# Kernel tuning notes

Hardware: AMD Instinct MI355X
Metric: run time of the kernel (lower is better)

The kernel has to match this reference:

```python
"""Two-layer YOCO-style hybrid decoder trunk: one RG-LRU (Griffin) layer followed by one
stick-breaking-attention layer that reads a single shared K/V computed from the residual
stream after the RG-LRU layer. Each layer has macaron half-step SwiGLU FFNs, sandwich RMSNorm
around every sub-layer, and a 4-head cross-attention into 256 memory tokens that shares the
layer's combined input / output projections with the main token mixer.

Inputs:  x (BATCH, SEQ, D_MODEL), mem (BATCH, 256, D_MODEL), plus parameters.
Output:  (BATCH, SEQ, D_MODEL).
"""
import math
import jax, jax.numpy as jnp
from jax import lax

D_MODEL = 1024
BATCH = 2
SEQ = 16384
DEPTH = 2

N_A = DEPTH // 2
N_B = DEPTH - N_A

HEAD_DIM = 64
MIX_W = D_MODEL
MEM_HEADS = 4
MEM_W = MEM_HEADS * HEAD_DIM
REC_W = MIX_W - MEM_W
REC_BLOCKS = REC_W // HEAD_DIM
SB_W = MIX_W - MEM_W
SB_HEADS = SB_W // HEAD_DIM
N_MEM = 256
CONV_W = 4
LRU_C = 8.0
D_FF = 2816
Q_BLOCK = 128
EPS = 1e-6


def rms_norm(x, g):
    xf = x.astype(jnp.float32)
    y = xf * lax.rsqrt(jnp.mean(xf * xf, axis=-1, keepdims=True) + EPS)
    return (y * g.astype(jnp.float32)).astype(x.dtype)


def swiglu(h, w_gate, w_up, w_down):
    return (jax.nn.silu(h @ w_gate) * (h @ w_up)) @ w_down


def causal_depthwise_conv(x, w, b):
    c = x.shape[-1]
    y = lax.conv_general_dilated(
        x, w[:, None, :].astype(x.dtype), window_strides=(1,),
        padding=[(CONV_W - 1, 0)], dimension_numbers=("NWC", "WIO", "NWC"),
        feature_group_count=c)
    return y + b


def rg_lru(xc, gate_w, gate_b, lam):
    bsz, s, _ = xc.shape
    xf = xc.astype(jnp.float32)
    xb = xf.reshape(bsz, s, REC_BLOCKS, HEAD_DIM)
    gates = jnp.einsum("bsnc,gncd->gbsnd", xb, gate_w.astype(jnp.float32))
    gates = gates.reshape(2, bsz, s, REC_W) + gate_b.astype(jnp.float32)[:, None, None, :]
    r = jax.nn.sigmoid(gates[0])
    i = jax.nn.sigmoid(gates[1])
    log_a = -LRU_C * r * jax.nn.softplus(-lam.astype(jnp.float32))
    a = jnp.exp(log_a)
    b = jnp.sqrt(-jnp.expm1(2.0 * log_a)) * (i * xf)

    def combine(c1, c2):
        a1, b1 = c1
        a2, b2 = c2
        return a1 * a2, a2 * b1 + b2

    _, h = lax.associative_scan(combine, (a, b), axis=1)
    return h.astype(xc.dtype)


def stick_breaking_attention(q, k, v):
    dtype = q.dtype
    q = q.astype(jnp.float32) * (1.0 / math.sqrt(HEAD_DIM))
    k = k.astype(jnp.float32)
    v = v.astype(jnp.float32)
    bsz, nh, s, dh = q.shape
    n_blk = s // Q_BLOCK
    ar = jnp.arange(Q_BLOCK)

    def q_block(qb):
        q_blk = lax.dynamic_slice_in_dim(q, qb * Q_BLOCK, Q_BLOCK, axis=2)
        t_idx = qb * Q_BLOCK + ar

        def body(i, carry):
            acc, log_rest = carry
            kb = qb - i
            k_blk = lax.dynamic_slice_in_dim(k, kb * Q_BLOCK, Q_BLOCK, axis=2)
            v_blk = lax.dynamic_slice_in_dim(v, kb * Q_BLOCK, Q_BLOCK, axis=2)
            z = jnp.einsum("bhqd,bhkd->bhqk", q_blk, k_blk)
            causal = (kb * Q_BLOCK + ar)[None, :] < t_idx[:, None]
            log_1mb = jnp.where(causal, jax.nn.log_sigmoid(-z), 0.0)
            suffix = lax.cumsum(log_1mb, axis=3, reverse=True) - log_1mb
            log_w = jax.nn.log_sigmoid(z) + suffix + log_rest[..., None]
            w = jnp.where(causal, jnp.exp(log_w), 0.0)
            acc = acc + jnp.einsum("bhqk,bhkd->bhqd", w, v_blk)
            log_rest = log_rest + jnp.sum(log_1mb, axis=3)
            return acc, log_rest

        init = (jnp.zeros((bsz, nh, Q_BLOCK, dh), jnp.float32),
                jnp.zeros((bsz, nh, Q_BLOCK), jnp.float32))
        acc, _ = lax.fori_loop(0, qb + 1, body, init)
        return acc

    out = lax.map(q_block, jnp.arange(n_blk))
    out = out.transpose(1, 0, 3, 2, 4).reshape(bsz, s, nh * dh)
    return out.astype(dtype)


def memory_attention(q_mem, mem_n, w_mem_kv):
    bsz, s, _ = q_mem.shape
    q = q_mem.reshape(bsz, s, MEM_HEADS, HEAD_DIM).astype(jnp.float32)
    kv = (mem_n @ w_mem_kv).reshape(bsz, N_MEM, 2, MEM_HEADS, HEAD_DIM).astype(jnp.float32)
    scores = jnp.einsum("bshd,bmhd->bhsm", q, kv[:, :, 0]) * (1.0 / math.sqrt(HEAD_DIM))
    p = jax.nn.softmax(scores, axis=-1)
    out = jnp.einsum("bhsm,bmhd->bshd", p, kv[:, :, 1])
    return out.reshape(bsz, s, MEM_W).astype(q_mem.dtype)


def setup_inputs(seed: int = 0) -> dict:
    key = jax.random.key(seed)
    ks = jax.random.split(key, 20)
    nrm = jax.random.normal
    d = D_MODEL
    x = nrm(ks[0], (BATCH, SEQ, d), jnp.float32)
    mem = nrm(ks[1], (BATCH, N_MEM, d), jnp.float32)
    ffn_w_gate = nrm(ks[2], (DEPTH, 2, d, D_FF), jnp.float32) * d ** -0.5
    ffn_w_up = nrm(ks[3], (DEPTH, 2, d, D_FF), jnp.float32) * d ** -0.5
    ffn_w_down = nrm(ks[4], (DEPTH, 2, D_FF, d), jnp.float32) * D_FF ** -0.5
    norm_g = 1.0 + 0.1 * nrm(ks[5], (DEPTH, 6, d), jnp.float32)
    mem_norm_g = 1.0 + 0.1 * nrm(ks[6], (DEPTH, d), jnp.float32)
    w_mem_kv = nrm(ks[7], (DEPTH, d, 2 * MEM_W), jnp.float32) * d ** -0.5
    w_mix_out = nrm(ks[8], (DEPTH, MIX_W, d), jnp.float32) * MIX_W ** -0.5
    a_w_in = nrm(ks[9], (N_A, d, 2 * REC_W + MEM_W), jnp.float32) * d ** -0.5
    a_conv_w = nrm(ks[10], (N_A, CONV_W, REC_W), jnp.float32) * CONV_W ** -0.5
    a_conv_b = 0.01 * nrm(ks[11], (N_A, REC_W), jnp.float32)
    a_gate_w = nrm(ks[12], (N_A, 2, REC_BLOCKS, HEAD_DIM, HEAD_DIM), jnp.float32) * HEAD_DIM ** -0.5
    a_gate_b = 0.01 * nrm(ks[13], (N_A, 2, REC_W), jnp.float32)
    u = jax.random.uniform(ks[14], (N_A, REC_W), jnp.float32, minval=0.9, maxval=0.999)
    p = u ** (1.0 / LRU_C)
    a_lambda = jnp.log(p) - jnp.log1p(-p)
    b_w_in = nrm(ks[15], (N_B, d, SB_W + MEM_W), jnp.float32) * d ** -0.5
    kv_norm_g = 1.0 + 0.1 * nrm(ks[16], (d,), jnp.float32)
    w_kv_shared = nrm(ks[17], (d, 2 * SB_W), jnp.float32) * d ** -0.5
    return {"x": x, "mem": mem, "ffn_w_gate": ffn_w_gate, "ffn_w_up": ffn_w_up,
            "ffn_w_down": ffn_w_down, "norm_g": norm_g, "mem_norm_g": mem_norm_g,
            "w_mem_kv": w_mem_kv, "w_mix_out": w_mix_out, "a_w_in": a_w_in,
            "a_conv_w": a_conv_w, "a_conv_b": a_conv_b, "a_gate_w": a_gate_w,
            "a_gate_b": a_gate_b, "a_lambda": a_lambda, "b_w_in": b_w_in,
            "kv_norm_g": kv_norm_g, "w_kv_shared": w_kv_shared}


def reference(x, mem, ffn_w_gate, ffn_w_up, ffn_w_down, norm_g, mem_norm_g, w_mem_kv,
              w_mix_out, a_w_in, a_conv_w, a_conv_b, a_gate_w, a_gate_b, a_lambda,
              b_w_in, kv_norm_g, w_kv_shared):
    bsz, s, _ = x.shape
    k_sh = v_sh = None
    for layer in range(DEPTH):
        g = norm_g[layer]
        if layer == N_A:
            kv = (rms_norm(x, kv_norm_g) @ w_kv_shared).reshape(bsz, s, 2, SB_HEADS, HEAD_DIM)
            k_sh = kv[:, :, 0].transpose(0, 2, 1, 3)
            v_sh = kv[:, :, 1].transpose(0, 2, 1, 3)
        f = swiglu(rms_norm(x, g[0]), ffn_w_gate[layer, 0], ffn_w_up[layer, 0], ffn_w_down[layer, 0])
        x = x + 0.5 * rms_norm(f, g[1])
        hn = rms_norm(x, g[2])
        mem_n = rms_norm(mem, mem_norm_g[layer])
        if layer < N_A:
            proj = hn @ a_w_in[layer]
            x_rec = proj[..., :REC_W]
            x_gate = proj[..., REC_W:2 * REC_W]
            q_mem = proj[..., 2 * REC_W:]
            xc = causal_depthwise_conv(x_rec, a_conv_w[layer], a_conv_b[layer])
            h_rec = rg_lru(xc, a_gate_w[layer], a_gate_b[layer], a_lambda[layer])
            y_main = jax.nn.gelu(x_gate) * h_rec
        else:
            proj = hn @ b_w_in[layer - N_A]
            q_sb = proj[..., :SB_W].reshape(bsz, s, SB_HEADS, HEAD_DIM).transpose(0, 2, 1, 3)
            q_mem = proj[..., SB_W:]
            y_main = stick_breaking_attention(q_sb, k_sh, v_sh)
        y_mem = memory_attention(q_mem, mem_n, w_mem_kv[layer])
        mix = jnp.concatenate([y_main, y_mem], axis=-1) @ w_mix_out[layer]
        x = x + rms_norm(mix, g[3])
        f = swiglu(rms_norm(x, g[4]), ffn_w_gate[layer, 1], ffn_w_up[layer, 1], ffn_w_down[layer, 1])
        x = x + 0.5 * rms_norm(f, g[5])
    return x
```

## Files before the change

### kernel.hip

```cpp
#include <hip/hip_runtime.h>
#include <hip/hip_cooperative_groups.h>
#include <cstdio>
#include <cstdint>
namespace cg = cooperative_groups;

typedef __bf16 mk_bf16x2_t __attribute__((ext_vector_type(2)));
typedef float mk_f32x2_t __attribute__((ext_vector_type(2)));
__device__ __forceinline__ unsigned pk2(float a, float b) { mk_f32x2_t v = {a, b}; mk_bf16x2_t r = __builtin_convertvector(v, mk_bf16x2_t); return __builtin_bit_cast(unsigned, r); }

namespace pg8 {
#define PG8_LAS __attribute__((address_space(3)))
typedef unsigned short bf16_t;
typedef short bf16x8 __attribute__((ext_vector_type(8)));
typedef float f32x4 __attribute__((ext_vector_type(4)));
typedef unsigned u32x4 __attribute__((ext_vector_type(4)));
constexpr int BM = 256, BK = 64, HALF = 128, HTB = HALF * BK * 2  , STAGE_BYTES = 8 * HTB, NXCD = 8, WGM = 8;

__host__ __device__ __forceinline__ int lds_byte(int r, int c) { const int st = (r >> 4) * 2 + (c >> 5), rr = r & 15, cc = c & 31, ob = rr * 64 + cc * 2; return st * 1024 + (ob ^ (((ob >> 9) & 1) << 5)); }
__host__ __device__ __forceinline__ void stage_rc(int b, int& R, int& C) { const int st = b / 1024, sb = b % 1024, swz = sb ^ (((sb >> 9) & 1) << 5); R = (st >> 1) * 16 + swz / 64; C = (st & 1) * 32 + (swz % 64) / 2; }
__host__ __device__ __forceinline__ int perm32(int rho) { const int n = rho >> 4, i = rho & 15; return 8 * (i >> 2) + 4 * n + (i & 3); }

struct Unit { int pm, pn; };
struct Gemm { const bf16_t* A; const bf16_t* Bt; int M, N, K; };

struct StaticOrder {
    int nM, nN, nwg, G, c;
    __host__ __device__ void init(int M, int N, int G_, int c_) { nM = M / BM; nN = N / BM; nwg = nM * nN; G = G_; c = c_; }
    __host__ __device__ bool next(int i, Unit& u) const {
        const long L = (long)i * G + c; if (L >= nwg) return false;
        int wgid = (int)L; { const int q = nwg / NXCD, r = nwg % NXCD, xcd = wgid % NXCD, off = wgid / NXCD; wgid = (xcd < r ? xcd * (q + 1) : r * (q + 1) + (xcd - r) * q) + off; }
        const int nig = WGM * nN, gid = wgid / nig, fm = gid * WGM, gsz = (nM - fm) < WGM ? (nM - fm) : WGM;
        u.pm = fm + ((wgid % nig) % gsz); u.pn = (wgid % nig) / gsz; return true;
    }
    __device__ __forceinline__ void a_ready(const Unit&) const {}
    __device__ __forceinline__ void done(const Unit&) const {}
};

struct RsOrder : StaticOrder {
    const float* rs; PG8_LAS unsigned char* rsl; mutable int k;
    __device__ __forceinline__ void a_ready(const Unit& u) const {
        if (rs) { if ((threadIdx.x >> 6) == 0) __builtin_amdgcn_global_load_lds((const unsigned*)(rs + 256 * u.pm + 4 * (threadIdx.x & 63)), (PG8_LAS unsigned*)(rsl + (k & 1) * 1024), 16, 0, 0); ++k; }
    }
};
struct EpiBf16S {
    static constexpr bool PERM = true, AFTER_DRAIN = false;
    bf16_t* O; int ldc; float scale; int scale_from_pn; const float* rs; int rs_mode; const PG8_LAS float* rsl;
    __device__ __forceinline__ void operator()(const f32x4 (&acc)[2][2][4][2], const Unit& u, int wr, int wc, int fr, int fq) const {
        const float s = (u.pn >= scale_from_pn) ? scale : 1.0f;
        int fr_ = fr, fq_ = fq; asm volatile("" : "+v"(fr_), "+v"(fq_));
        const int row0 = u.pm * BM + wr * 64 + fr_, col0 = u.pn * BM + wc * 32 + 8 * fq_;
        f32x4 c0[2], c1[2];
#pragma unroll
        for (int bj = 0; bj < 2; ++bj) { c0[bj] = (f32x4){s, s, s, s}; c1[bj] = c0[bj];
            if (rs_mode == 2) { c0[bj] = *(const f32x4*)(rs + col0 + bj * HALF) * s; c1[bj] = *(const f32x4*)(rs + col0 + bj * HALF + 4) * s; } }
#pragma unroll
        for (int ai = 0; ai < 2; ++ai)
#pragma unroll
            for (int m = 0; m < 4; ++m) { const int row = row0 + ai * HALF + m * 16; bf16_t* rowp = O + (size_t)row * ldc + col0;
                const float sr = (rs_mode == 1) ? rsl[ai * HALF + wr * 64 + m * 16 + fr_] : 1.0f;
#pragma unroll
                for (int bj = 0; bj < 2; ++bj) { const f32x4 v0 = acc[ai][bj][m][0] * (c0[bj] * sr), v1 = acc[ai][bj][m][1] * (c1[bj] * sr);
                    u32x4 w; w.x = pk2(v0[0], v0[1]); w.y = pk2(v0[2], v0[3]); w.z = pk2(v1[0], v1[1]); w.w = pk2(v1[2], v1[3]);
                    *(u32x4*)(rowp + bj * HALF) = w; } }
    }
};
struct EpiSwiGLU {
    static constexpr bool PERM = true, AFTER_DRAIN = false;
    bf16_t* O; int ldc; const PG8_LAS float* rsl;
    __device__ __forceinline__ void operator()(const f32x4 (&acc)[2][2][4][2], const Unit& u, int wr, int wc, int fr, int fq) const {
        int fr_ = fr, fq_ = fq; asm volatile("" : "+v"(fr_), "+v"(fq_));
        const int row0 = u.pm * BM + wr * 64 + fr_, col0 = u.pn * HALF + wc * 32 + 8 * fq_;
#pragma unroll
        for (int ai = 0; ai < 2; ++ai)
#pragma unroll
            for (int m = 0; m < 4; ++m) { const int row = row0 + ai * HALF + m * 16; bf16_t* rowp = O + (size_t)row * ldc + col0;
                const float sr = rsl[ai * HALF + wr * 64 + m * 16 + fr_];
                float h[8];
#pragma unroll
                for (int n = 0; n < 2; ++n)
#pragma unroll
                    for (int j = 0; j < 4; ++j) { const float g = acc[ai][0][m][n][j] * sr, up = acc[ai][1][m][n][j] * sr;
                        h[4 * n + j] = g * __builtin_amdgcn_rcpf(1.0f + __builtin_amdgcn_exp2f(-1.44269504f * g)) * up; }
                u32x4 w; w.x = pk2(h[0], h[1]); w.y = pk2(h[2], h[3]); w.z = pk2(h[4], h[5]); w.w = pk2(h[6], h[7]);
                *(u32x4*)rowp = w; }
    }
};

struct EpiU {
    static constexpr bool PERM = true, AFTER_DRAIN = false;
    bf16_t* O; int ldc; float scale; int scale_from_pn; int mode; const float* rs; int rs_mode; PG8_LAS unsigned char* rsl; mutable int k;
    __device__ __forceinline__ void operator()(const f32x4 (&acc)[2][2][4][2], const Unit& u, int wr, int wc, int fr, int fq) const {
        const PG8_LAS float* slot = (const PG8_LAS float*)(rsl + (k & 1) * 1024); if (rs_mode == 1) ++k;
        if (mode == 0) { EpiBf16S e{O, ldc, scale, scale_from_pn, rs, rs_mode, slot}; e(acc, u, wr, wc, fr, fq); }
        else { EpiSwiGLU e{O, ldc, slot}; e(acc, u, wr, wc, fr, fq); }
    }
};
template <class Epi, class Sched, bool ALIGN_EPI, bool SP2, int KC>
__device__ __forceinline__ void gemm_phase(PG8_LAS unsigned char* lds, const Gemm g, const Sched& S, const Epi& E) {
    const int tid = threadIdx.x, wid = __builtin_amdgcn_readfirstlane(tid >> 6), lane = tid & 63, wr = wid >> 2, wc = wid & 3, fr = lane & 15, fq = lane >> 4;
    constexpr int K = KC, nt = K / BK;
    unsigned voffA[2], voffB[2];
#pragma unroll
    for (int i = 0; i < 2; ++i) { int R, C; stage_rc(tid * 16 + i * 8192, R, C); const int Rb = Epi::PERM ? ((R & ~31) + perm32(R & 31)) : R;
        voffA[i] = (unsigned)(R * K + C) * 2u; voffB[i] = (unsigned)(Rb * K + C) * 2u; }
    const size_t kstep = (size_t)(BK * 2);
    const size_t hstep = (size_t)HALF * K * 2;
    const size_t tstep = 2 * hstep;
    const unsigned ldsw = (unsigned)wid * 1024u;
    const int aoff = lds_byte(wr * 64 + fr, fq * 8), boff = lds_byte(wc * 32 + fr, fq * 8);
#define PG8_SA(b, h) (((b) * 2 + (h)) * HTB)
#define PG8_SB(b, h) ((4 + (b) * 2 + (h)) * HTB)
#define PG8_STAGE(bufoff, gbase, voff) do { _Pragma("unroll") for (int _i = 0; _i < 2; ++_i) \
        __builtin_amdgcn_global_load_lds((const unsigned*)((const char*)(gbase) + (voff)[_i]), (PG8_LAS unsigned*)(lds + (bufoff) + ldsw + _i * 8192), 16, 0, 0); } while (0)
#define PG8_LDA(dst, b, h) do { _Pragma("unroll") for (int m = 0; m < 4; ++m) _Pragma("unroll") for (int k = 0; k < 2; ++k) dst[m][k] = *(const PG8_LAS bf16x8*)(lds + PG8_SA(b, h) + aoff + m * 2048 + k * 1024); } while (0)
#define PG8_LDB(dst, b, h) do { _Pragma("unroll") for (int n = 0; n < 2; ++n) _Pragma("unroll") for (int k = 0; k < 2; ++k) dst[n][k] = *(const PG8_LAS bf16x8*)(lds + PG8_SB(b, h) + boff + n * 2048 + k * 1024); } while (0)
#define PG8_MMA(ai, bj, At, Bt) do { __builtin_amdgcn_s_setprio(1); _Pragma("unroll") for (int m = 0; m < 4; ++m) _Pragma("unroll") for (int n = 0; n < 2; ++n) _Pragma("unroll") for (int k = 0; k < 2; ++k) \
        acc[ai][bj][m][n] = __builtin_amdgcn_mfma_f32_16x16x32_bf16(Bt[n][k], At[m][k], acc[ai][bj][m][n], 0, 0, 0); __builtin_amdgcn_s_setprio(0); } while (0)
#define PG8_WAIT_V(n) asm volatile("s_waitcnt vmcnt(" #n ")" ::: "memory")
#define PG8_WAIT_L(n) asm volatile("s_waitcnt lgkmcnt(" #n ")" ::: "memory")
#define PG8_BAR __builtin_amdgcn_s_barrier()
#define PG8_SCHED __builtin_amdgcn_sched_barrier(0)
    Unit cur, nxt; int ui = 0;
    if (!S.next(0, cur)) return;
    f32x4 acc[2][2][4][2];
#pragma unroll
    for (int a = 0; a < 2; ++a)
#pragma unroll
// ... 95 lines not shown
typedef short bf16x8 __attribute__((ext_vector_type(8)));

constexpr int NB = 2, SEQ = 16384, M = NB * SEQ, D = 1024, FF = 2816, RW = 768, MW = 256, NMEM = 256, NH = 12, PROJ_LD = 2 * RW + MW;
constexpr int TC = 128, NCHUNK = SEQ / TC, NBLK = 12;
constexpr float EPS = 1e-6f, QSCALE = 0.18033688f  , LOG2E = 1.44269504f;
#ifndef DUP_MISC
#define DUP_MISC 1
#endif
#ifndef ROWS_R
#define ROWS_R 4
#endif
#ifndef DUP_PRO
#define DUP_PRO DUP_MISC
#endif
#ifndef DUP_SA
#define DUP_SA DUP_MISC
#endif
#ifndef DUP_SC
#define DUP_SC DUP_MISC
#endif
#ifndef DUP_MA
#define DUP_MA DUP_MISC
#endif
#ifndef DUP_SB
#define DUP_SB DUP_MISC
#endif
#ifndef DUP_SYNC
#define DUP_SYNC 1
#endif
#ifndef DUP_GEMM
#define DUP_GEMM 1
#endif
constexpr int NWAVES = 8, NTHR = 512;
constexpr int LDS_BYTES = 131072 + 1024 + 2048;

constexpr size_t MiB = 1u << 20;
constexpr size_t SZ_WGU = (size_t)2 * FF * D * 2, SZ_WD = (size_t)D * FF * 2;
constexpr size_t WS_WGU = 1 * MiB, WS_WD = WS_WGU + 4 * SZ_WGU, WS_WAIN = WS_WD + 4 * SZ_WD, WS_WBIN = WS_WAIN + (size_t)PROJ_LD * D * 2,
                 WS_WKV = WS_WBIN + (size_t)D * D * 2, WS_WMIX = WS_WKV + (size_t)2 * RW * D * 2, WS_Z = WS_WMIX + (size_t)2 * D * D * 2, WS_WEND = WS_Z + (size_t)2048 * D * 2;
static_assert(WS_WEND <= 88 * MiB, "weights region");
constexpr size_t WS_XN = 88 * MiB;
constexpr size_t WS_Y = 152 * MiB;
constexpr size_t WS_H = 216 * MiB;
constexpr size_t WS_KV = 392 * MiB;
constexpr size_t WS_CZ = 488 * MiB;
constexpr size_t WS_AGG = 496 * MiB;
constexpr size_t WS_GWT = 500 * MiB;
constexpr size_t WS_RS = 504 * MiB;
constexpr size_t WS_END = 512 * MiB;

__device__ __forceinline__ float bflo(unsigned w) { return __uint_as_float(w << 16); }
__device__ __forceinline__ float bfhi(unsigned w) { return __uint_as_float(w & 0xffff0000u); }
__device__ __forceinline__ float bf2f(bf16 v) { return __uint_as_float(((unsigned)v) << 16); }
__device__ __forceinline__ bf16 f2bf(float f) { return (bf16)(pk2(f, 0.f) & 0xffffu); }
__device__ __forceinline__ float wave_sum(float v) {
#pragma unroll
    for (int o = 1; o < 64; o <<= 1) v += __shfl_xor(v, o);
    return v;
}
#define LDS_WAIT() asm volatile("s_waitcnt lgkmcnt(0)" ::: "memory")
#define MFMA32(a, b, c) __builtin_amdgcn_mfma_f32_32x32x16_bf16((a), (b), (c), 0, 0, 0)

__device__ __forceinline__ void tr_item(const float* W, int K, int N, bf16* WT, int mode, int row_off, LAS float* scr, int item, int lane, const float* gk) {
    const int nblk = N / 32, kb = item / nblk, nb = item % nblk, k0 = 64 * kb, n0 = 32 * nb;
#pragma unroll
    for (int i = 0; i < 8; ++i) { const int kk = 8 * i + (lane >> 3); const float gsc = gk ? gk[k0 + kk] : 1.0f;
        const f32x4 v = *(const f32x4*)(W + (size_t)(k0 + kk) * N + n0 + 4 * (lane & 7)) * gsc;
// ... 64 lines not shown
            for (int j = 0; j < 4; ++j) s2 += (v[k][j].x * v[k][j].x + v[k][j].y * v[k][j].y) + (v[k][j].z * v[k][j].z + v[k][j].w * v[k][j].w);
            r[k] = rsqrtf(wave_sum(s2) * (1.0f / D) + EPS); if (rsout && lane == 0) rsout[m0 + k * ms] = r[k]; }
        if (N1) {
#pragma unroll
            for (int j = 0; j < 4; ++j) { const f32x4 g = *(const f32x4*)(g1 + 4 * lane + 256 * j);
#pragma unroll
                for (int k = 0; k < R; ++k) { const f32x4 o = v[k][j] * g * r[k]; v2u w; w.x = pk2(o.x, o.y); w.y = pk2(o.z, o.w); *(v2u*)(N1 + (size_t)(m0 + k * ms) * D + 4 * lane + 256 * j) = w; } }
        }
        if (N2) {
#pragma unroll
            for (int j = 0; j < 4; ++j) { const f32x4 g = *(const f32x4*)(g2 + 4 * lane + 256 * j);
#pragma unroll
                for (int k = 0; k < R; ++k) { const f32x4 o = v[k][j] * g * r[k]; v2u w; w.x = pk2(o.x, o.y); w.y = pk2(o.z, o.w); *(v2u*)(N2 + (size_t)(m0 + k * ms) * D + 4 * lane + 256 * j) = w; } }
        }
    }
}
__device__ __forceinline__ void row_job(const float* xr, const bf16* fr, const float* gf, float coef, float* xo, const float* g1, bf16* n1, const float* g2, bf16* n2, int lane) {
    row_jobs<1, false, false>(xr, fr, gf, coef, xo, g1, n1, g2, n2, 0, 0, lane);
}

__device__ __forceinline__ int kappa(int rho) { return 16 * ((rho >> 2) & 1) + 4 * (rho >> 3) + (rho & 3); }
__device__ __forceinline__ bf16x8 pack8(const f32x16& w, int s) {
    v4u p; p.x = pk2(w[8 * s + 0], w[8 * s + 1]); p.y = pk2(w[8 * s + 2], w[8 * s + 3]); p.z = pk2(w[8 * s + 4], w[8 * s + 5]); p.w = pk2(w[8 * s + 6], w[8 * s + 7]);
    return __builtin_bit_cast(bf16x8, p);
}
__device__ __forceinline__ void store_o(bf16* yrow, const f32x16& o0, const f32x16& o1, float sc, int hh) {
#pragma unroll
    for (int g = 0; g < 4; ++g) {
        v2u a; a.x = pk2(o0[4 * g] * sc, o0[4 * g + 1] * sc); a.y = pk2(o0[4 * g + 2] * sc, o0[4 * g + 3] * sc); *(v2u*)(yrow + 8 * g + 4 * hh) = a;
        v2u b; b.x = pk2(o1[4 * g] * sc, o1[4 * g + 1] * sc); b.y = pk2(o1[4 * g + 2] * sc, o1[4 * g + 3] * sc); *(v2u*)(yrow + 32 + 8 * g + 4 * hh) = b;
    }
}

__device__ __forceinline__ void mem_attn_unit(const bf16* Q, int ldq, int qcol, const bf16* CZ, int l, bf16* Y, int unit, int lane) {
    const int tile = unit >> 2, h = unit & 3, r = lane & 31, hh = lane >> 5;
    const int tok0 = tile * 32, b = tok0 / SEQ;
    bf16x8 qf[4];
#pragma unroll
    for (int s = 0; s < 4; ++s) qf[s] = *(const bf16x8*)(Q + (size_t)(tok0 + r) * ldq + qcol + h * 64 + 16 * s + 8 * hh);
    const bf16* Kb = CZ + (size_t)(l * 512 + b * 256 + kappa(r)) * 2048 + 1024 + l * 512 + h * 64 + 8 * hh;
    const bf16* Vb = CZ + (size_t)(1024 + l * 512 + 256 + h * 64 + r) * 2048 + l * 512 + b * 256 + 16 * hh;
    float mrun = -1e30f, lsum = 0.f;
    f32x16 o0, o1;
#pragma unroll
    for (int i = 0; i < 16; ++i) { o0[i] = 0.f; o1[i] = 0.f; }
    bf16x8 kf[4], vf[2][2];
#pragma unroll
    for (int s = 0; s < 4; ++s) kf[s] = *(const bf16x8*)(Kb + 16 * s);
#pragma unroll
    for (int dt = 0; dt < 2; ++dt)
#pragma unroll
        for (int s = 0; s < 2; ++s) vf[dt][s] = *(const bf16x8*)(Vb + (size_t)dt * 32 * 2048 + 8 * s);
    for (int kt = 0; kt < 8; ++kt) {
        bf16x8 kn[4], vn[2][2];
        const int ktn = kt < 7 ? kt + 1 : 7;
#pragma unroll
        for (int s = 0; s < 4; ++s) kn[s] = *(const bf16x8*)(Kb + (size_t)ktn * 32 * 2048 + 16 * s);
#pragma unroll
        for (int dt = 0; dt < 2; ++dt)
#pragma unroll
            for (int s = 0; s < 2; ++s) vn[dt][s] = *(const bf16x8*)(Vb + (size_t)dt * 32 * 2048 + ktn * 32 + 8 * s);
        f32x16 st;
#pragma unroll
        for (int i = 0; i < 16; ++i) st[i] = 0.f;
#pragma unroll
        for (int s = 0; s < 4; ++s) st = MFMA32(kf[s], qf[s], st);
        float mx = st[0];
#pragma unroll
        for (int i = 1; i < 16; ++i) mx = fmaxf(mx, st[i]);
        mx = fmaxf(mx, __shfl_xor(mx, 32));
        const float mnew = fmaxf(mrun, mx), alpha = __builtin_amdgcn_exp2f(mrun - mnew);
        mrun = mnew;
        float ps = 0.f;
#pragma unroll
        for (int i = 0; i < 16; ++i) { st[i] = __builtin_amdgcn_exp2f(st[i] - mnew); ps += st[i]; }
        lsum = lsum * alpha + ps;
#pragma unroll
        for (int i = 0; i < 16; ++i) { o0[i] *= alpha; o1[i] *= alpha; }
        const bf16x8 p0 = pack8(st, 0), p1 = pack8(st, 1);
        o0 = MFMA32(vf[0][0], p0, o0); o0 = MFMA32(vf[0][1], p1, o0);
        o1 = MFMA32(vf[1][0], p0, o1); o1 = MFMA32(vf[1][1], p1, o1);
#pragma unroll
        for (int s = 0; s < 4; ++s) kf[s] = kn[s];
        vf[0][0] = vn[0][0]; vf[0][1] = vn[0][1]; vf[1][0] = vn[1][0]; vf[1][1] = vn[1][1];
    }
    const float tot = lsum + __shfl_xor(lsum, 32);
    store_o(Y + (size_t)(tok0 + r) * D + RW + h * 64, o0, o1, 1.0f / tot, hh);
}

__device__ __forceinline__ void sb_attn_unit(const bf16* Q, const bf16* KB, const bf16* VT, bf16* Y, int unit, int lane) {
    const int qt = unit & 511, bh = unit >> 9, h = bh % NH, b = bh / NH, r = lane & 31, hh = lane >> 5;
    const size_t tok0 = (size_t)b * SEQ + qt * 32;
    bf16x8 qf[4];
#pragma unroll
    for (int s = 0; s < 4; ++s) qf[s] = *(const bf16x8*)(Q + (tok0 + r) * D + h * 64 + 16 * s + 8 * hh);
    const bf16* Kb = KB + ((size_t)b * SEQ + kappa(r)) * RW + h * 64 + 8 * hh;
    const bf16* Vb = VT + (size_t)(h * 64 + r) * M + (size_t)b * SEQ + 16 * hh;
    float rest = 0.f;
    f32x16 o0, o1;
#pragma unroll
    for (int i = 0; i < 16; ++i) { o0[i] = 0.f; o1[i] = 0.f; }
    bf16x8 kf[4], vf[2][2];
#pragma unroll
    for (int s = 0; s < 4; ++s) kf[s] = *(const bf16x8*)(Kb + (size_t)qt * 32 * RW + 16 * s);
#pragma unroll
    for (int dt = 0; dt < 2; ++dt)
#pragma unroll
        for (int s = 0; s < 2; ++s) vf[dt][s] = *(const bf16x8*)(Vb + (size_t)dt * 32 * M + qt * 32 + 8 * s);
    for (int kt = qt; kt >= 0; --kt) {
        bf16x8 kn[4], vn[2][2];
        const int ktn = kt > 0 ? kt - 1 : 0;
#pragma unroll
        for (int s = 0; s < 4; ++s) kn[s] = *(const bf16x8*)(Kb + (size_t)ktn * 32 * RW + 16 * s);
#pragma unroll
        for (int dt = 0; dt < 2; ++dt)
#pragma unroll
            for (int s = 0; s < 2; ++s) vn[dt][s] = *(const bf16x8*)(Vb + (size_t)dt * 32 * M + ktn * 32 + 8 * s);
        f32x16 z;
#pragma unroll
        for (int i = 0; i < 16; ++i) z[i] = 0.f;
// ... 182 lines not shown
            const unsigned og = xb_add(&bar[XB_TOP], 1u);
            const unsigned tg = og / nx;
            if (og + 1u == (tg + 1u) * nx) xb_add(&bar[XB_TOPGEN], 1u);
            else XB_SPIN(xb_ld(&bar[XB_TOPGEN]) == tg, bar);
            __builtin_amdgcn_fence(__ATOMIC_ACQUIRE, "agent");
            xb_add(&bar[XB_XGEN(b.x)], 1u);
            asm volatile("s_waitcnt vmcnt(0)" ::: "memory");
        } else {
            XB_SPIN(xb_ld(&bar[XB_XGEN(b.x)]) == gen, bar);
            __builtin_amdgcn_fence(__ATOMIC_ACQUIRE, "agent");
            asm volatile("s_waitcnt vmcnt(0)" ::: "memory");
        }
    }
    __syncthreads();
}


#define KARG_ ((const unsigned char __attribute__((address_space(4)))*)__builtin_amdgcn_kernarg_segment_ptr())
#define IN_(i) (*(const float* const __attribute__((address_space(4)))*)(KARG_ + 8 * (i)))
#define OUT_ (*(float* const __attribute__((address_space(4)))*)(KARG_ + 144))
#define WSP_ (*(unsigned char* const __attribute__((address_space(4)))*)(KARG_ + 152))
struct Args { const float* in[18]; float* out; unsigned char* ws; int cg_sync; int pad; };
__global__ void __launch_bounds__(NTHR, 2) yoco_fwd(Args args) {
    extern __shared__ __attribute__((aligned(16))) unsigned char lds_raw[];
    LAS unsigned char* lds = (LAS unsigned char*)lds_raw;
    cg::grid_group grid = cg::this_grid();
    if (threadIdx.x < 256) ((LAS unsigned*)(lds + 131072))[threadIdx.x] = 0u;
    __syncthreads();
    const XcdBarrier xbar = xcd_barrier_post((unsigned*)WSP_, (volatile LAS unsigned*)(lds + 131072));
    const int tid = threadIdx.x, lane = tid & 63, wave = __builtin_amdgcn_readfirstlane(tid >> 6);
    const int G = gridDim.x, bx = blockIdx.x;
    const int gw = bx * NWAVES + wave, ngw = G * NWAVES;
#define WSB(off) ((bf16*)(WSP_ + (off)))
#define GEMM(KC, Aptr, Bptr, Mm, Nn, cid, Optr, ldo, scl, from, md, rsp, rsm) do { pg8::Gemm g_{(const pg8::bf16_t*)(Aptr), (const pg8::bf16_t*)(Bptr), (Mm), (Nn), (KC)}; pg8::RsOrder S_; S_.init((Mm), (Nn), G, (cid)); S_.rs = ((rsm) == 1) ? (const float*)(rsp) : (const float*)nullptr; S_.rsl = lds + 132096; S_.k = 0; \
        pg8::EpiU E_{(pg8::bf16_t*)(Optr), (ldo), (scl), (from), (md), (rsp), (rsm), lds + 132096, 0}; pg8::gemm_phase<pg8::EpiU, pg8::RsOrder, true, true, (KC)>(lds, g_, S_, E_); if (DUP_GEMM > 1) { asm volatile("" ::: "memory"); pg8::gemm_phase<pg8::EpiU, pg8::RsOrder, true, true, (KC)>(lds, g_, S_, E_); } } while (0)
#define ROWS(XIB, XOB, xin, xout, gf, coef, rso) do { for (int m = gw; m < M; m += ROWS_R * ngw) row_jobs<ROWS_R, XIB, XOB>((xin), WSB(WS_XN), (gf), (coef), (xout), (const float*)nullptr, (bf16*)nullptr, (const float*)nullptr, (bf16*)nullptr, m, ngw, lane, (rso)); } while (0)
#define RS_ ((float*)(WSP_ + WS_RS))
#define XB_ ((bf16*)OUT_ + (size_t)M * D)
#define XB2_ WSB(WS_Y)
#define GSYNC() do { xcd_barrier(xbar); if (DUP_SYNC > 1) xcd_barrier(xbar); } while (0)
#define DUPX(n, ...) do { __VA_ARGS__; if ((n) > 1) { asm volatile("" ::: "memory"); __VA_ARGS__; } if ((n) > 2) { asm volatile("" ::: "memory"); __VA_ARGS__; } } while (0)
#define NORMG(l, k) (IN_(5) + ((l) * 6 + (k)) * D)
    constexpr int NOSC = 1 << 30;
    for (int rep_ = 0; rep_ < DUP_PRO; ++rep_) {
        LAS float* scr = (LAS float*)(lds + wave * 16384);
        constexpr int I_FF = 16 * 88, I_DN = 44 * 32, I_AIN = 16 * 56, I_BIN = 16 * 32, I_KV = 16 * 48, I_MIX = 16 * 32, I_MKV = 16 * 16;
        constexpr int NITEMS = 12 * I_FF + I_AIN + I_BIN + I_KV + 2 * I_MIX + 2 * I_MKV;
        static_assert(I_FF == I_DN, "item counts");
        for (int it = gw; it < NITEMS; it += ngw) {
            int r = it; const float* W; int K = D, N = D, mode = 0; bf16* WT; const float* gk = nullptr;
            if (r < 4 * I_FF) { const int sub = r / I_FF; W = IN_(2) + (size_t)sub * D * FF; N = FF; WT = WSB(WS_WGU) + (size_t)sub * 2 * FF * D; mode = 1; r %= I_FF; gk = NORMG(sub >> 1, (sub & 1) ? 4 : 0); }
            else if ((r -= 4 * I_FF) < 4 * I_FF) { const int sub = r / I_FF; W = IN_(3) + (size_t)sub * D * FF; N = FF; WT = WSB(WS_WGU) + (size_t)sub * 2 * FF * D; mode = 2; r %= I_FF; gk = NORMG(sub >> 1, (sub & 1) ? 4 : 0); }
            else if ((r -= 4 * I_FF) < 4 * I_DN) { const int sub = r / I_DN; W = IN_(4) + (size_t)sub * FF * D; K = FF; WT = WSB(WS_WD) + (size_t)sub * D * FF; r %= I_DN; }
            else if ((r -= 4 * I_DN) < I_AIN) { W = IN_(9); N = PROJ_LD; WT = WSB(WS_WAIN); gk = NORMG(0, 2); }
            else if ((r -= I_AIN) < I_BIN) { W = IN_(15); WT = WSB(WS_WBIN); gk = NORMG(1, 2); }
            else if ((r -= I_BIN) < I_KV) { W = IN_(17); N = 2 * RW; WT = WSB(WS_WKV); gk = IN_(16); }
            else if ((r -= I_KV) < 2 * I_MIX) { const int sub = r / I_MIX; W = IN_(8) + (size_t)sub * D * D; WT = WSB(WS_WMIX) + (size_t)sub * D * D; r %= I_MIX; }
            else { r -= 2 * I_MIX; const int sub = r / I_MKV; W = IN_(7) + (size_t)sub * D * 512; N = 512; WT = WSB(WS_Z) + (size_t)(1024 + sub * 512) * D; r %= I_MKV; }
            tr_item(W, K, N, WT, mode, 0, scr, r, lane, gk);
        }
        for (int idx = gw * 64 + lane; idx < 12 * 128 * 64; idx += ngw * 64) { const int in_ = idx & 63, row = (idx >> 6) & 127, nn = idx >> 13, g_ = row >> 6, out_ = row & 63;
            WSB(WS_GWT)[idx] = f2bf(IN_(12)[((size_t)(g_ * NBLK + nn) * 64 + in_) * 64 + out_]); }
        for (int j = gw; j < 1024; j += ngw) { const int l = j >> 9, rr = j & 511; row_job(IN_(1) + (size_t)rr * D, nullptr, nullptr, 0.f, nullptr, IN_(6) + l * D, WSB(WS_Z) + (size_t)j * D, nullptr, nullptr, lane); }
        for (int m = gw; m < M; m += ROWS_R * ngw) row_jobs<ROWS_R, false, true>(IN_(0), (const bf16*)nullptr, (const float*)nullptr, 0.f, XB_, (const float*)nullptr, (bf16*)nullptr, (const float*)nullptr, (bf16*)nullptr, m, ngw, lane, RS_);
    }
    if (*(const int __attribute__((address_space(4)))*)(KARG_ + 160)) grid.sync();
    GSYNC();
    GEMM(D, XB_, WSB(WS_WGU), M, 2 * FF, bx, WSB(WS_H), FF, 1.0f, NOSC, 1, RS_, 1);
    GSYNC();
    GEMM(FF, WSB(WS_H), WSB(WS_WD), M, D, bx, WSB(WS_XN), D, 1.0f, NOSC, 0, (const float*)nullptr, 0);
    GSYNC();
    ROWS(false, true, IN_(0), XB_, NORMG(0, 1), 0.5f, RS_);
    GSYNC();
    GEMM(D, XB_, WSB(WS_WAIN), M, PROJ_LD, bx, WSB(WS_H), PROJ_LD, QSCALE, 6, 0, RS_, 1);
    GEMM(D, WSB(WS_Z), WSB(WS_Z), 2048, 2048, (bx + 64) % G, WSB(WS_CZ), 2048, 1.0f, NOSC, 0, (const float*)nullptr, 0);
    GSYNC();
    for (int u = bx; u < NB * NCHUNK * NBLK; u += G) scan_a_unit(lds, WSB(WS_H), IN_(10), IN_(11), WSB(WS_GWT), IN_(13), IN_(14), WSB(WS_KV), WSB(WS_KV) + (size_t)M * RW, (float*)(WSP_ + WS_AGG), u, tid);
    if (DUP_SA > 1) { asm volatile("" ::: "memory"); for (int u = bx; u < NB * NCHUNK * NBLK; u += G) scan_a_unit(lds, WSB(WS_H), IN_(10), IN_(11), WSB(WS_GWT), IN_(13), IN_(14), WSB(WS_KV), WSB(WS_KV) + (size_t)M * RW, (float*)(WSP_ + WS_AGG), u, tid); }
    if (DUP_SA > 2) { asm volatile("" ::: "memory"); for (int u = bx; u < NB * NCHUNK * NBLK; u += G) scan_a_unit(lds, WSB(WS_H), IN_(10), IN_(11), WSB(WS_GWT), IN_(13), IN_(14), WSB(WS_KV), WSB(WS_KV) + (size_t)M * RW, (float*)(WSP_ + WS_AGG), u, tid); }
    GSYNC();
    DUPX(DUP_SC, for (int u = bx; u < NB * NCHUNK * NBLK; u += G) scan_c_unit(lds, WSB(WS_H), WSB(WS_KV), WSB(WS_KV) + (size_t)M * RW, (const float*)(WSP_ + WS_AGG), WSB(WS_Y), u, tid));
    DUPX(DUP_MA, for (int u = gw; u < (M / 32) * 4; u += ngw) mem_attn_unit(WSB(WS_H), PROJ_LD, 2 * RW, WSB(WS_CZ), 0, WSB(WS_Y), u, lane));
    GSYNC();
    GEMM(D, WSB(WS_Y), WSB(WS_WMIX), M, D, bx, WSB(WS_XN), D, 1.0f, NOSC, 0, (const float*)nullptr, 0);
    GSYNC();
    ROWS(true, true, XB_, XB_, NORMG(0, 3), 1.0f, RS_);
    GSYNC();
    GEMM(D, XB_, WSB(WS_WGU) + (size_t)1 * 2 * FF * D, M, 2 * FF, bx, WSB(WS_H), FF, 1.0f, NOSC, 1, RS_, 1);
    GSYNC();
    GEMM(FF, WSB(WS_H), WSB(WS_WD) + (size_t)1 * D * FF, M, D, bx, WSB(WS_XN), D, 1.0f, NOSC, 0, (const float*)nullptr, 0);
    GSYNC();
    ROWS(true, true, XB_, XB_, NORMG(0, 5), 0.5f, RS_);
    GSYNC();
    GEMM(D, XB_, WSB(WS_WKV), M, RW, bx, WSB(WS_KV), RW, 1.0f, NOSC, 0, RS_, 1);
    GEMM(D, WSB(WS_WKV) + (size_t)RW * D, XB_, RW, M, (bx + G / 2) % G, WSB(WS_KV) + (size_t)M * RW, M, 1.0f, NOSC, 0, RS_, 2);
    GEMM(D, XB_, WSB(WS_WGU) + (size_t)2 * 2 * FF * D, M, 2 * FF, bx, WSB(WS_H), FF, 1.0f, NOSC, 1, RS_, 1);
    GSYNC();
    GEMM(FF, WSB(WS_H), WSB(WS_WD) + (size_t)2 * D * FF, M, D, bx, WSB(WS_XN), D, 1.0f, NOSC, 0, (const float*)nullptr, 0);
    GSYNC();
    ROWS(true, true, XB_, XB_, NORMG(1, 1), 0.5f, RS_);
    GSYNC();
    GEMM(D, XB_, WSB(WS_WBIN), M, D, bx, WSB(WS_H), D, QSCALE, 0, 0, RS_, 1);
    GSYNC();
    DUPX(DUP_SB, for (int u = gw; u < NB * NH * 512; u += ngw) sb_attn_unit(WSB(WS_H), WSB(WS_KV), WSB(WS_KV) + (size_t)M * RW, WSB(WS_Y), u, lane));
    DUPX(DUP_MA, for (int u = gw; u < (M / 32) * 4; u += ngw) mem_attn_unit(WSB(WS_H), D, RW, WSB(WS_CZ), 1, WSB(WS_Y), u, lane));
    GSYNC();
    GEMM(D, WSB(WS_Y), WSB(WS_WMIX) + (size_t)D * D, M, D, bx, WSB(WS_XN), D, 1.0f, NOSC, 0, (const float*)nullptr, 0);
    GSYNC();
    ROWS(true, true, XB_, XB2_, NORMG(1, 3), 1.0f, RS_);
    GSYNC();
    GEMM(D, XB2_, WSB(WS_WGU) + (size_t)3 * 2 * FF * D, M, 2 * FF, bx, WSB(WS_H), FF, 1.0f, NOSC, 1, RS_, 1);
    GSYNC();
    GEMM(FF, WSB(WS_H), WSB(WS_WD) + (size_t)3 * D * FF, M, D, bx, WSB(WS_XN), D, 1.0f, NOSC, 0, (const float*)nullptr, 0);
    GSYNC();
    ROWS(true, false, XB2_, OUT_, NORMG(1, 5), 0.5f, (float*)nullptr);
}

#undef IN_
#undef XB_
#undef RS_
#undef XB2_
#undef OUT_
#undef WSP_
extern "C" void kernel_launch(void* const* d_in, const int* in_sizes, int n_in, void* d_out, int out_size, void* d_ws, size_t ws_size, hipStream_t stream) {
    static int grid = 0;
    if (grid == 0) {
        if (n_in != 18 || out_size != M * D || ws_size < WS_END) { fprintf(stderr, "kernel_launch: unexpected shapes (n_in %d out %d ws %zu)\n", n_in, out_size, ws_size); grid = -1; return; }
        int dev = 0, cus = 0, per_cu = 0;
        hipGetDevice(&dev); hipDeviceGetAttribute(&cus, hipDeviceAttributeMultiprocessorCount, dev);
        if (hipFuncSetAttribute((const void*)yoco_fwd, hipFuncAttributeMaxDynamicSharedMemorySize, LDS_BYTES) != hipSuccess) { fprintf(stderr, "kernel_launch: hipFuncSetAttribute failed\n"); grid = -1; return; }
        if (hipOccupancyMaxActiveBlocksPerMultiprocessor(&per_cu, (const void*)yoco_fwd, NTHR, LDS_BYTES) != hipSuccess || per_cu < 1) { fprintf(stderr, "kernel_launch: occupancy query says %d\n", per_cu); per_cu = 1; }
        (void)hipGetLastError();
        grid = cus;
    }
    if (grid < 0) return;
    if (hipMemsetAsync(d_ws, 0, XCD_BAR_WORDS * 4, stream) != hipSuccess) { fprintf(stderr, "kernel_launch: memset of the barrier words failed\n"); return; }
    Args a{};
    for (int i = 0; i < 18; ++i) a.in[i] = (const float*)d_in[i];
// ... 6 lines not shown
```

Before: 2.883 ms.

## Stage memory-attention K/V in LDS per batch-head and drop row-scale LDS prefetch

The memory cross-attention now runs as a block-cooperative phase. Each group of blocks loads one (batch, head) pair's 256 keys and values into padded LDS once, and its waves then stream query tiles against that shared copy. Before, every wave re-read K/V from global memory with register prefetch. Separately, the GEMM epilogue reads per-row RMS scales straight from global memory instead of prefetching them into LDS via global_load_lds, which removes the RsOrder scheduler and 2 KB of LDS. The new mem-attn phase adds __syncthreads and an assignment of blocks to head pairs that may load-balance unevenly.

Result: no change. 2.875 ms, median of 2 (-0.3%).

```diff
diff --git a/kernel.hip b/kernel.hip
--- a/kernel.hip
+++ b/kernel.hip
@@ -36,15 +36,9 @@
     __device__ __forceinline__ void done(const Unit&) const {}
 };
 
-struct RsOrder : StaticOrder {
-    const float* rs; PG8_LAS unsigned char* rsl; mutable int k;
-    __device__ __forceinline__ void a_ready(const Unit& u) const {
-        if (rs) { if ((threadIdx.x >> 6) == 0) __builtin_amdgcn_global_load_lds((const unsigned*)(rs + 256 * u.pm + 4 * (threadIdx.x & 63)), (PG8_LAS unsigned*)(rsl + (k & 1) * 1024), 16, 0, 0); ++k; }
-    }
-};
 struct EpiBf16S {
     static constexpr bool PERM = true, AFTER_DRAIN = false;
-    bf16_t* O; int ldc; float scale; int scale_from_pn; const float* rs; int rs_mode; const PG8_LAS float* rsl;
+    bf16_t* O; int ldc; float scale; int scale_from_pn; const float* rs; int rs_mode;
     __device__ __forceinline__ void operator()(const f32x4 (&acc)[2][2][4][2], const Unit& u, int wr, int wc, int fr, int fq) const {
         const float s = (u.pn >= scale_from_pn) ? scale : 1.0f;
         int fr_ = fr, fq_ = fq; asm volatile("" : "+v"(fr_), "+v"(fq_));
@@ -57,7 +51,7 @@
         for (int ai = 0; ai < 2; ++ai)
 #pragma unroll
             for (int m = 0; m < 4; ++m) { const int row = row0 + ai * HALF + m * 16; bf16_t* rowp = O + (size_t)row * ldc + col0;
-                const float sr = (rs_mode == 1) ? rsl[ai * HALF + wr * 64 + m * 16 + fr_] : 1.0f;
+                const float sr = (rs_mode == 1) ? rs[row] : 1.0f;
 #pragma unroll
                 for (int bj = 0; bj < 2; ++bj) { const f32x4 v0 = acc[ai][bj][m][0] * (c0[bj] * sr), v1 = acc[ai][bj][m][1] * (c1[bj] * sr);
                     u32x4 w; w.x = pk2(v0[0], v0[1]); w.y = pk2(v0[2], v0[3]); w.z = pk2(v1[0], v1[1]); w.w = pk2(v1[2], v1[3]);
@@ -66,7 +60,7 @@
 };
 struct EpiSwiGLU {
     static constexpr bool PERM = true, AFTER_DRAIN = false;
-    bf16_t* O; int ldc; const PG8_LAS float* rsl;
+    bf16_t* O; int ldc; const float* rs;
     __device__ __forceinline__ void operator()(const f32x4 (&acc)[2][2][4][2], const Unit& u, int wr, int wc, int fr, int fq) const {
         int fr_ = fr, fq_ = fq; asm volatile("" : "+v"(fr_), "+v"(fq_));
         const int row0 = u.pm * BM + wr * 64 + fr_, col0 = u.pn * HALF + wc * 32 + 8 * fq_;
@@ -74,7 +68,7 @@
         for (int ai = 0; ai < 2; ++ai)
 #pragma unroll
             for (int m = 0; m < 4; ++m) { const int row = row0 + ai * HALF + m * 16; bf16_t* rowp = O + (size_t)row * ldc + col0;
-                const float sr = rsl[ai * HALF + wr * 64 + m * 16 + fr_];
+                const float sr = rs[row];
                 float h[8];
 #pragma unroll
                 for (int n = 0; n < 2; ++n)
@@ -88,11 +82,10 @@
 
 struct EpiU {
     static constexpr bool PERM = true, AFTER_DRAIN = false;
-    bf16_t* O; int ldc; float scale; int scale_from_pn; int mode; const float* rs; int rs_mode; PG8_LAS unsigned char* rsl; mutable int k;
+    bf16_t* O; int ldc; float scale; int scale_from_pn; int mode; const float* rs; int rs_mode;
     __device__ __forceinline__ void operator()(const f32x4 (&acc)[2][2][4][2], const Unit& u, int wr, int wc, int fr, int fq) const {
-        const PG8_LAS float* slot = (const PG8_LAS float*)(rsl + (k & 1) * 1024); if (rs_mode == 1) ++k;
-        if (mode == 0) { EpiBf16S e{O, ldc, scale, scale_from_pn, rs, rs_mode, slot}; e(acc, u, wr, wc, fr, fq); }
-        else { EpiSwiGLU e{O, ldc, slot}; e(acc, u, wr, wc, fr, fq); }
+        if (mode == 0) { EpiBf16S e{O, ldc, scale, scale_from_pn, rs, rs_mode}; e(acc, u, wr, wc, fr, fq); }
+        else { EpiSwiGLU e{O, ldc, rs}; e(acc, u, wr, wc, fr, fq); }
     }
 };
 template <class Epi, class Sched, bool ALIGN_EPI, bool SP2, int KC>
@@ -254,7 +247,7 @@
 #define DUP_GEMM 1
 #endif
 constexpr int NWAVES = 8, NTHR = 512;
-constexpr int LDS_BYTES = 131072 + 1024 + 2048;
+constexpr int LDS_BYTES = 131072 + 1024;
 
 constexpr size_t MiB = 1u << 20;
 constexpr size_t SZ_WGU = (size_t)2 * FF * D * 2, SZ_WD = (size_t)D * FF * 2;
@@ -385,60 +378,64 @@
     }
 }
 
-__device__ __forceinline__ void mem_attn_unit(const bf16* Q, int ldq, int qcol, const bf16* CZ, int l, bf16* Y, int unit, int lane) {
-    const int tile = unit >> 2, h = unit & 3, r = lane & 31, hh = lane >> 5;
-    const int tok0 = tile * 32, b = tok0 / SEQ;
-    bf16x8 qf[4];
-#pragma unroll
-    for (int s = 0; s < 4; ++s) qf[s] = *(const bf16x8*)(Q + (size_t)(tok0 + r) * ldq + qcol + h * 64 + 16 * s + 8 * hh);
-    const bf16* Kb = CZ + (size_t)(l * 512 + b * 256 + kappa(r)) * 2048 + 1024 + l * 512 + h * 64 + 8 * hh;
-    const bf16* Vb = CZ + (size_t)(1024 + l * 512 + 256 + h * 64 + r) * 2048 + l * 512 + b * 256 + 16 * hh;
-    float mrun = -1e30f, lsum = 0.f;
-    f32x16 o0, o1;
-#pragma unroll
-    for (int i = 0; i < 16; ++i) { o0[i] = 0.f; o1[i] = 0.f; }
-    bf16x8 kf[4], vf[2][2];
-#pragma unroll
-    for (int s = 0; s < 4; ++s) kf[s] = *(const bf16x8*)(Kb + 16 * s);
-#pragma unroll
-    for (int dt = 0; dt < 2; ++dt)
-#pragma unroll
-        for (int s = 0; s < 2; ++s) vf[dt][s] = *(const bf16x8*)(Vb + (size_t)dt * 32 * 2048 + 8 * s);
-    for (int kt = 0; kt < 8; ++kt) {
-        bf16x8 kn[4], vn[2][2];
-        const int ktn = kt < 7 ? kt + 1 : 7;
-#pragma unroll
-        for (int s = 0; s < 4; ++s) kn[s] = *(const bf16x8*)(Kb + (size_t)ktn * 32 * 2048 + 16 * s);
-#pragma unroll
-        for (int dt = 0; dt < 2; ++dt)
-#pragma unroll
-            for (int s = 0; s < 2; ++s) vn[dt][s] = *(const bf16x8*)(Vb + (size_t)dt * 32 * 2048 + ktn * 32 + 8 * s);
-        f32x16 st;
-#pragma unroll
-        for (int i = 0; i < 16; ++i) st[i] = 0.f;
-#pragma unroll
-        for (int s = 0; s < 4; ++s) st = MFMA32(kf[s], qf[s], st);
-        float mx = st[0];
-#pragma unroll
-        for (int i = 1; i < 16; ++i) mx = fmaxf(mx, st[i]);
-        mx = fmaxf(mx, __shfl_xor(mx, 32));
-        const float mnew = fmaxf(mrun, mx), alpha = __builtin_amdgcn_exp2f(mrun - mnew);
-        mrun = mnew;
-        float ps = 0.f;
-#pragma unroll
-        for (int i = 0; i < 16; ++i) { st[i] = __builtin_amdgcn_exp2f(st[i] - mnew); ps += st[i]; }
-        lsum = lsum * alpha + ps;
-#pragma unroll
-        for (int i = 0; i < 16; ++i) { o0[i] *= alpha; o1[i] *= alpha; }
-        const bf16x8 p0 = pack8(st, 0), p1 = pack8(st, 1);
-        o0 = MFMA32(vf[0][0], p0, o0); o0 = MFMA32(vf[0][1], p1, o0);
-        o1 = MFMA32(vf[1][0], p0, o1); o1 = MFMA32(vf[1][1], p1, o1);
-#pragma unroll
-        for (int s = 0; s < 4; ++s) kf[s] = kn[s];
-        vf[0][0] = vn[0][0]; vf[0][1] = vn[0][1]; vf[1][0] = vn[1][0]; vf[1][1] = vn[1][1];
-    }
-    const float tot = lsum + __shfl_xor(lsum, 32);
-    store_o(Y + (size_t)(tok0 + r) * D + RW + h * 64, o0, o1, 1.0f / tot, hh);
+constexpr int MK_LD = 72, MV_LD = 264;
+__device__ __forceinline__ void mem_attn_phase(LAS unsigned char* lds, const bf16* Q, int ldq, int qcol, const bf16* CZ, int l, bf16* Y, int bx, int G, int tid) {
+    const int np = (G >= 8) ? 8 : 1, pair = bx % np, j = bx / np, nper = (G + np - 1 - pair) / np;
+    LAS bf16* Ks = (LAS bf16*)lds; LAS bf16* Vs = Ks + 256 * MK_LD;
+    int tid_o = tid; asm volatile("" : "+v"(tid_o)); tid_o &= 511;
+    const int lane = tid_o & 63, wave = tid_o >> 6, r = lane & 31, hh = lane >> 5;
+    for (int pr = pair; pr < 8; pr += np) {
+        const int b = pr >> 2, h = pr & 3;
+        __syncthreads();
+#pragma unroll
+        for (int it = 0; it < 4; ++it) { const int idx = tid_o + NTHR * it;
+            { const int key = idx >> 3, ck = idx & 7; *(LAS v4u*)(Ks + key * MK_LD + 8 * ck) = *(const v4u*)(CZ + (size_t)(l * 512 + b * 256 + key) * 2048 + 1024 + l * 512 + h * 64 + 8 * ck); }
+            { const int d = idx >> 5, ck = idx & 31; *(LAS v4u*)(Vs + d * MV_LD + 8 * ck) = *(const v4u*)(CZ + (size_t)(1024 + l * 512 + 256 + h * 64 + d) * 2048 + l * 512 + b * 256 + 8 * ck); } }
+        __syncthreads();
+        for (int t = j * NWAVES + wave; t < SEQ / 32; t += nper * NWAVES) {
+            const size_t tok0 = (size_t)b * SEQ + t * 32;
+            bf16x8 qf[4];
+#pragma unroll
+            for (int s = 0; s < 4; ++s) qf[s] = *(const bf16x8*)(Q + (tok0 + r) * ldq + qcol + h * 64 + 16 * s + 8 * hh);
+            float mrun = -1e30f, lsum = 0.f;
+            f32x16 o0, o1;
+#pragma unroll
+            for (int i = 0; i < 16; ++i) { o0[i] = 0.f; o1[i] = 0.f; }
+#pragma unroll 2
+            for (int kt = 0; kt < 8; ++kt) {
+                bf16x8 kf[4], vf[2][2];
+#pragma unroll
+                for (int s = 0; s < 4; ++s) kf[s] = *(const LAS bf16x8*)(Ks + (kt * 32 + kappa(r)) * MK_LD + 16 * s + 8 * hh);
+#pragma unroll
+                for (int dt = 0; dt < 2; ++dt)
+#pragma unroll
+                    for (int s = 0; s < 2; ++s) vf[dt][s] = *(const LAS bf16x8*)(Vs + (dt * 32 + r) * MV_LD + kt * 32 + 16 * hh + 8 * s);
+                f32x16 st;
+#pragma unroll
+                for (int i = 0; i < 16; ++i) st[i] = 0.f;
+#pragma unroll
+                for (int s = 0; s < 4; ++s) st = MFMA32(kf[s], qf[s], st);
+                float mx = st[0];
+#pragma unroll
+                for (int i = 1; i < 16; ++i) mx = fmaxf(mx, st[i]);
+                mx = fmaxf(mx, __shfl_xor(mx, 32));
+                const float mnew = fmaxf(mrun, mx), alpha = __builtin_amdgcn_exp2f(mrun - mnew);
+                mrun = mnew;
+                float ps = 0.f;
+#pragma unroll
+                for (int i = 0; i < 16; ++i) { st[i] = __builtin_amdgcn_exp2f(st[i] - mnew); ps += st[i]; }
+                lsum = lsum * alpha + ps;
+#pragma unroll
+                for (int i = 0; i < 16; ++i) { o0[i] *= alpha; o1[i] *= alpha; }
+                const bf16x8 p0 = pack8(st, 0), p1 = pack8(st, 1);
+                o0 = MFMA32(vf[0][0], p0, o0); o0 = MFMA32(vf[0][1], p1, o0);
+                o1 = MFMA32(vf[1][0], p0, o1); o1 = MFMA32(vf[1][1], p1, o1);
+            }
+            const float tot = lsum + __shfl_xor(lsum, 32);
+            store_o(Y + (tok0 + r) * D + RW + h * 64, o0, o1, 1.0f / tot, hh);
+        }
+    }
+    __syncthreads();
 }
 
 __device__ __forceinline__ void sb_attn_unit(const bf16* Q, const bf16* KB, const bf16* VT, bf16* Y, int unit, int lane) {
@@ -687,17 +684,19 @@
     const int G = gridDim.x, bx = blockIdx.x;
     const int gw = bx * NWAVES + wave, ngw = G * NWAVES;
 #define WSB(off) ((bf16*)(WSP_ + (off)))
-#define GEMM(KC, Aptr, Bptr, Mm, Nn, cid, Optr, ldo, scl, from, md, rsp, rsm) do { pg8::Gemm g_{(const pg8::bf16_t*)(Aptr), (const pg8::bf16_t*)(Bptr), (Mm), (Nn), (KC)}; pg8::RsOrder S_; S_.init((Mm), (Nn), G, (cid)); S_.rs = ((rsm) == 1) ? (const float*)(rsp) : (const float*)nullptr; S_.rsl = lds + 132096; S_.k = 0; \
-        pg8::EpiU E_{(pg8::bf16_t*)(Optr), (ldo), (scl), (from), (md), (rsp), (rsm), lds + 132096, 0}; pg8::gemm_phase<pg8::EpiU, pg8::RsOrder, true, true, (KC)>(lds, g_, S_, E_); if (DUP_GEMM > 1) { asm volatile("" ::: "memory"); pg8::gemm_phase<pg8::EpiU, pg8::RsOrder, true, true, (KC)>(lds, g_, S_, E_); } } while (0)
-#define ROWS(XIB, XOB, xin, xout, gf, coef, rso) do { for (int m = gw; m < M; m += ROWS_R * ngw) row_jobs<ROWS_R, XIB, XOB>((xin), WSB(WS_XN), (gf), (coef), (xout), (const float*)nullptr, (bf16*)nullptr, (const float*)nullptr, (bf16*)nullptr, m, ngw, lane, (rso)); } while (0)
+#define GEMM(KC, Aptr, Bptr, Mm, Nn, cid, Optr, ldo, scl, from, md, rsp, rsm) do { pg8::Gemm g_{(const pg8::bf16_t*)(Aptr), (const pg8::bf16_t*)(Bptr), (Mm), (Nn), (KC)}; pg8::StaticOrder S_; S_.init((Mm), (Nn), G, (cid)); \
+        pg8::EpiU E_{(pg8::bf16_t*)(Optr), (ldo), (scl), (from), (md), (rsp), (rsm)}; pg8::gemm_phase<pg8::EpiU, pg8::StaticOrder, true, true, (KC)>(lds, g_, S_, E_); if (DUP_GEMM > 1) { asm volatile("" ::: "memory"); pg8::gemm_phase<pg8::EpiU, pg8::StaticOrder, true, true, (KC)>(lds, g_, S_, E_); } } while (0)
+#define ROWS(XIB, XOB, xin, xout, gf, coef, rso) do { OPQ_IDS for (int m = gw; m < M; m += ROWS_R * ngw) row_jobs<ROWS_R, XIB, XOB>((xin), WSB(WS_XN), (gf), (coef), (xout), (const float*)nullptr, (bf16*)nullptr, (const float*)nullptr, (bf16*)nullptr, m, ngw, lane, (rso)); } while (0)
 #define RS_ ((float*)(WSP_ + WS_RS))
 #define XB_ ((bf16*)OUT_ + (size_t)M * D)
 #define XB2_ WSB(WS_Y)
 #define GSYNC() do { xcd_barrier(xbar); if (DUP_SYNC > 1) xcd_barrier(xbar); } while (0)
-#define DUPX(n, ...) do { __VA_ARGS__; if ((n) > 1) { asm volatile("" ::: "memory"); __VA_ARGS__; } if ((n) > 2) { asm volatile("" ::: "memory"); __VA_ARGS__; } } while (0)
+#define DUPX(n, ...) do { OPQ_IDS __VA_ARGS__; if ((n) > 1) { asm volatile("" ::: "memory"); __VA_ARGS__; } if ((n) > 2) { asm volatile("" ::: "memory"); __VA_ARGS__; } } while (0)
+#define OPQ_IDS int tid_o = threadIdx.x; asm volatile("" : "+v"(tid_o)); tid_o &= 511; const int tid = tid_o, lane = tid_o & 63; (void)tid; (void)lane;
 #define NORMG(l, k) (IN_(5) + ((l) * 6 + (k)) * D)
     constexpr int NOSC = 1 << 30;
     for (int rep_ = 0; rep_ < DUP_PRO; ++rep_) {
+        OPQ_IDS
         LAS float* scr = (LAS float*)(lds + wave * 16384);
         constexpr int I_FF = 16 * 88, I_DN = 44 * 32, I_AIN = 16 * 56, I_BIN = 16 * 32, I_KV = 16 * 48, I_MIX = 16 * 32, I_MKV = 16 * 16;
         constexpr int NITEMS = 12 * I_FF + I_AIN + I_BIN + I_KV + 2 * I_MIX + 2 * I_MKV;
@@ -730,12 +729,12 @@
     GEMM(D, XB_, WSB(WS_WAIN), M, PROJ_LD, bx, WSB(WS_H), PROJ_LD, QSCALE, 6, 0, RS_, 1);
     GEMM(D, WSB(WS_Z), WSB(WS_Z), 2048, 2048, (bx + 64) % G, WSB(WS_CZ), 2048, 1.0f, NOSC, 0, (const float*)nullptr, 0);
     GSYNC();
-    for (int u = bx; u < NB * NCHUNK * NBLK; u += G) scan_a_unit(lds, WSB(WS_H), IN_(10), IN_(11), WSB(WS_GWT), IN_(13), IN_(14), WSB(WS_KV), WSB(WS_KV) + (size_t)M * RW, (float*)(WSP_ + WS_AGG), u, tid);
+    { OPQ_IDS for (int u = bx; u < NB * NCHUNK * NBLK; u += G) scan_a_unit(lds, WSB(WS_H), IN_(10), IN_(11), WSB(WS_GWT), IN_(13), IN_(14), WSB(WS_KV), WSB(WS_KV) + (size_t)M * RW, (float*)(WSP_ + WS_AGG), u, tid); }
     if (DUP_SA > 1) { asm volatile("" ::: "memory"); for (int u = bx; u < NB * NCHUNK * NBLK; u += G) scan_a_unit(lds, WSB(WS_H), IN_(10), IN_(11), WSB(WS_GWT), IN_(13), IN_(14), WSB(WS_KV), WSB(WS_KV) + (size_t)M * RW, (float*)(WSP_ + WS_AGG), u, tid); }
     if (DUP_SA > 2) { asm volatile("" ::: "memory"); for (int u = bx; u < NB * NCHUNK * NBLK; u += G) scan_a_unit(lds, WSB(WS_H), IN_(10), IN_(11), WSB(WS_GWT), IN_(13), IN_(14), WSB(WS_KV), WSB(WS_KV) + (size_t)M * RW, (float*)(WSP_ + WS_AGG), u, tid); }
     GSYNC();
     DUPX(DUP_SC, for (int u = bx; u < NB * NCHUNK * NBLK; u += G) scan_c_unit(lds, WSB(WS_H), WSB(WS_KV), WSB(WS_KV) + (size_t)M * RW, (const float*)(WSP_ + WS_AGG), WSB(WS_Y), u, tid));
-    DUPX(DUP_MA, for (int u = gw; u < (M / 32) * 4; u += ngw) mem_attn_unit(WSB(WS_H), PROJ_LD, 2 * RW, WSB(WS_CZ), 0, WSB(WS_Y), u, lane));
+    mem_attn_phase(lds, WSB(WS_H), PROJ_LD, 2 * RW, WSB(WS_CZ), 0, WSB(WS_Y), bx, G, tid);
     GSYNC();
     GEMM(D, WSB(WS_Y), WSB(WS_WMIX), M, D, bx, WSB(WS_XN), D, 1.0f, NOSC, 0, (const float*)nullptr, 0);
     GSYNC();
@@ -758,7 +757,7 @@
     GEMM(D, XB_, WSB(WS_WBIN), M, D, bx, WSB(WS_H), D, QSCALE, 0, 0, RS_, 1);
     GSYNC();
     DUPX(DUP_SB, for (int u = gw; u < NB * NH * 512; u += ngw) sb_attn_unit(WSB(WS_H), WSB(WS_KV), WSB(WS_KV) + (size_t)M * RW, WSB(WS_Y), u, lane));
-    DUPX(DUP_MA, for (int u = gw; u < (M / 32) * 4; u += ngw) mem_attn_unit(WSB(WS_H), D, RW, WSB(WS_CZ), 1, WSB(WS_Y), u, lane));
+    mem_attn_phase(lds, WSB(WS_H), D, RW, WSB(WS_CZ), 1, WSB(WS_Y), bx, G, tid);
     GSYNC();
     GEMM(D, WSB(WS_Y), WSB(WS_WMIX) + (size_t)D * D, M, D, bx, WSB(WS_XN), D, 1.0f, NOSC, 0, (const float*)nullptr, 0);
     GSYNC();
```
